# Optimization experiments

Hardware: AMD Instinct MI355X
Metric: run time of the kernel (lower is better)

The kernel has to match this reference:

```python
"""Hybrid streaming encoder trunk, one inference step: DEPTH layers run for two request groups that share every parameter array.

Layer (post-norm stream x, already LayerNorm-ed):
  proj = x @ w_in + b_in, whose columns are partitioned into
    [q_a | k_a | v_a | g_a | q_b | k_b | v_b | g_b | q_idx | k_idx | w_idx | r_a | r_b]
  branch A: stick-breaking attention (H_A heads, strictly causal per frame, no positional term) * silu(g_a)
  branch B: DSA sparse attention (indexer top-k over chunk-admissible keys, gathered multi-query softmax
            attention with the shared T5 relative-position bias) * silu(g_b)
  merged = sigmoid(r_a) * (y_a @ w_proj_a) + sigmoid(r_b) * (y_b @ w_proj_b)
  x <- LayerNorm(ALPHA * x + merged @ w_out)            (DeepNorm post-norm)

Inputs:
  x_prompt (BATCH, SEQ, D_MODEL), x_sample (DEC_BATCH, DEC_SEQ, D_MODEL)
  cache_sb_k, cache_sb_v   (DEPTH, DEC_BATCH, PAST_LEN, H_A, HD_A)
  cache_dsa_k, cache_dsa_v (DEPTH, DEC_BATCH, PAST_LEN, HD_B)
  cache_idx_k              (DEPTH, DEC_BATCH, PAST_LEN, D_IDX)
  weights: ln_in_g, ln_in_b (D_MODEL,); w_in (DEPTH, D_MODEL, D_IN); b_in (DEPTH, D_IN);
           w_proj_a (DEPTH, W_A, D_MODEL); w_proj_b (DEPTH, W_B, D_MODEL); w_out (DEPTH, D_MODEL, D_MODEL);
           ln_g, ln_b (DEPTH, D_MODEL); rel_bias (N_BUCKETS, H_B) shared by all layers.
Returns the tuple
  (y_prompt (BATCH, SEQ, D_MODEL), y_sample (DEC_BATCH, DEC_SEQ, D_MODEL),
   new_sb_k_p, new_sb_v_p (DEPTH, BATCH, SEQ, H_A, HD_A), new_dsa_k_p, new_dsa_v_p (DEPTH, BATCH, SEQ, HD_B),
   new_idx_k_p (DEPTH, BATCH, SEQ, D_IDX),
   new_sb_k_s, new_sb_v_s (DEPTH, DEC_BATCH, DEC_SEQ, H_A, HD_A), new_dsa_k_s, new_dsa_v_s (DEPTH, DEC_BATCH, DEC_SEQ, HD_B),
   new_idx_k_s (DEPTH, DEC_BATCH, DEC_SEQ, D_IDX))
"""
import math
import jax, jax.numpy as jnp
from jax import lax
import numpy as np

D_MODEL = 1024
BATCH = 32
SEQ = 2048
DEPTH = 4
DEC_BATCH = 8
DEC_SEQ = 64
PAST_LEN = 1024

CHUNK = 64
Q_BLOCK = 128
H_A = 8
HD_A = 64
W_A = H_A * HD_A
H_B = 8
HD_B = 64
W_B = H_B * HD_B
H_IDX = 8
D_IDX = 64
MAX_SELECT = 256
N_BUCKETS = 32
MAX_DISTANCE = 128
LN_EPS = 1e-5
ALPHA = (2 * DEPTH) ** 0.25
BETA = (8 * DEPTH) ** -0.25
SB_SCALE = HD_A ** -0.5
ATT_SCALE = HD_B ** -0.5
SPLIT_SIZES = (W_A, W_A, W_A, W_A, W_B, HD_B, HD_B, W_B, H_IDX * D_IDX, D_IDX, H_IDX, D_MODEL, D_MODEL)
D_IN = 4 * W_A + 2 * W_B + 2 * HD_B + H_IDX * D_IDX + D_IDX + H_IDX + 2 * D_MODEL


def layer_norm(x, g, b):
    xf = x.astype(jnp.float32)
    mu = jnp.mean(xf, axis=-1, keepdims=True)
    var = jnp.mean(jnp.square(xf - mu), axis=-1, keepdims=True)
    return ((xf - mu) * lax.rsqrt(var + LN_EPS) * g + b).astype(x.dtype)


def t5_bucket(rel):
    '''Bidirectional T5 bucket of rel = key_pos - query_pos (int32).'''
    half = N_BUCKETS // 2
    max_exact = half // 2
    n = jnp.abs(rel)
    n_f = jnp.maximum(n, 1).astype(jnp.float32)
    large = max_exact + (jnp.log(n_f / max_exact) / math.log(MAX_DISTANCE / max_exact)
                         * (half - max_exact)).astype(jnp.int32)
    large = jnp.minimum(large, half - 1)
    return jnp.where(rel > 0, half, 0) + jnp.where(n < max_exact, n, large)


def stick_breaking(q, k, v, q_pos, k_pos):
    '''q (B,T,H,d), k/v (B,L,H,d) -> (B,T,H,d).
    A[t,s] = sigmoid(z_ts) * prod_{s<j<t} (1 - sigmoid(z_tj)), s < t, in log space.'''
    z = jnp.einsum('bthd,bshd->bhts', q, k).astype(jnp.float32) * SB_SCALE
    before = k_pos[None, :] < q_pos[:, None]
    log_keep = jnp.where(before, jax.nn.log_sigmoid(-z), 0.0)
    later = lax.cumsum(log_keep, axis=3, reverse=True) - log_keep
    a = jnp.where(before, jnp.exp(jax.nn.log_sigmoid(z) + later), 0.0)
    return jnp.einsum('bhts,bshd->bthd', a.astype(v.dtype), v)


def sparse_attention(q, k, v, q_idx, w_idx, k_idx, q_pos, k_pos, rel_bias, n_select):
    '''DSA: q (B,T,H_B,HD_B), k/v (B,L,HD_B), q_idx (B,T,H_IDX,D_IDX), w_idx (B,T,H_IDX), k_idx (B,L,D_IDX).'''
    admissible = (k_pos[None, :] // CHUNK) <= (q_pos[:, None] // CHUNK)
    head_scores = jax.nn.relu(jnp.einsum('bthi,bsi->bths', q_idx, k_idx).astype(jnp.float32))
    index_score = jnp.einsum('bth,bths->bts', w_idx.astype(jnp.float32), head_scores)
    index_score = jnp.where(admissible[None], index_score, -jnp.inf)
    _, sel = lax.top_k(index_score, n_select)
    sel_pos = k_pos[sel]
    valid = (sel_pos // CHUNK) <= (q_pos[None, :, None] // CHUNK)
    gather = jax.vmap(lambda rows, idx: rows[idx])
    k_sel = gather(k, sel)
    v_sel = gather(v, sel)
    logits = jnp.einsum('bthd,btkd->bhtk', q, k_sel).astype(jnp.float32) * ATT_SCALE
    bias = rel_bias[t5_bucket(sel_pos - q_pos[None, :, None])]
    logits = logits + jnp.moveaxis(bias, 3, 1).astype(jnp.float32)
    logits = jnp.where(valid[:, None], logits, -jnp.inf)
    p = jax.nn.softmax(logits, axis=-1)
    return jnp.einsum('bhtk,btkd->bthd', p.astype(v.dtype), v_sel)


def _to_blocks(a):
    b, t = a.shape[:2]
    return jnp.moveaxis(a.reshape(b, t // Q_BLOCK, Q_BLOCK, *a.shape[2:]), 1, 0)


def _from_blocks(a):
    a = jnp.moveaxis(a, 0, 1)
    return a.reshape(a.shape[0], a.shape[1] * a.shape[2], *a.shape[3:])


def _blockwise(fn, q_arrays, q_pos):
    '''Apply fn to 128-query blocks (keys stay whole).'''
    xs = tuple(_to_blocks(a) for a in q_arrays) + (q_pos.reshape(-1, Q_BLOCK),)
    return _from_blocks(lax.map(lambda args: fn(*args), xs))


def _split_points():
    return [int(c) for c in np.cumsum(SPLIT_SIZES)[:-1]]


def trunk_layer(x, past, q_pos, k_pos, blocked, n_select, w_in, b_in, w_pa, w_pb, w_out, ln_g, ln_b, rel_bias):
    b, t, _ = x.shape
    proj = x @ w_in + b_in
    (q_a, k_a, v_a, g_a, q_b, k_b, v_b, g_b, q_i, k_i, w_i, r_a, r_b) = jnp.split(proj, _split_points(), axis=-1)
    q_a = q_a.reshape(b, t, H_A, HD_A)
    k_a = k_a.reshape(b, t, H_A, HD_A)
    v_a = v_a.reshape(b, t, H_A, HD_A)
    q_b = q_b.reshape(b, t, H_B, HD_B)
    q_i = q_i.reshape(b, t, H_IDX, D_IDX)
    new_rows = (k_a, v_a, k_b, v_b, k_i)
    if past is not None:
        k_a, v_a, k_b, v_b, k_i = (jnp.concatenate([p, n], axis=1) for p, n in zip(past, new_rows))
    if blocked:
        y_a = _blockwise(lambda qa, qp: stick_breaking(qa, k_a, v_a, qp, k_pos), (q_a,), q_pos)
        y_b = _blockwise(lambda qb, qi, wi, qp: sparse_attention(qb, k_b, v_b, qi, wi, k_i, qp, k_pos, rel_bias, n_select),
                         (q_b, q_i, w_i), q_pos)
    else:
        y_a = stick_breaking(q_a, k_a, v_a, q_pos, k_pos)
        y_b = sparse_attention(q_b, k_b, v_b, q_i, w_i, k_i, q_pos, k_pos, rel_bias, n_select)
    y_a = y_a.reshape(b, t, W_A) * jax.nn.silu(g_a)
    y_b = y_b.reshape(b, t, W_B) * jax.nn.silu(g_b)
    merged = jax.nn.sigmoid(r_a) * (y_a @ w_pa) + jax.nn.sigmoid(r_b) * (y_b @ w_pb)
    x = layer_norm(ALPHA * x + merged @ w_out, ln_g, ln_b)
    return x, new_rows


def setup_inputs(seed: int = 0) -> dict:
    key = jax.random.key(seed)
    ks = jax.random.split(key, 18)
    nrm = jax.random.normal
    f32 = jnp.float32
    col_scale = jnp.concatenate([jnp.full((n,), s, f32) for n, s in zip(
        SPLIT_SIZES, (1.0, 1.0, BETA, 1.0, 1.0, 1.0, BETA, 1.0, 1.0, 1.0, 1.0, 1.0, 1.0))])
    return {
        'x_prompt': nrm(ks[0], (BATCH, SEQ, D_MODEL), f32),
        'x_sample': nrm(ks[1], (DEC_BATCH, DEC_SEQ, D_MODEL), f32),
        'cache_sb_k': nrm(ks[2], (DEPTH, DEC_BATCH, PAST_LEN, H_A, HD_A), f32),
        'cache_sb_v': BETA * nrm(ks[3], (DEPTH, DEC_BATCH, PAST_LEN, H_A, HD_A), f32),
        'cache_dsa_k': nrm(ks[4], (DEPTH, DEC_BATCH, PAST_LEN, HD_B), f32),
        'cache_dsa_v': BETA * nrm(ks[5], (DEPTH, DEC_BATCH, PAST_LEN, HD_B), f32),
        'cache_idx_k': nrm(ks[6], (DEPTH, DEC_BATCH, PAST_LEN, D_IDX), f32),
        'ln_in_g': 1.0 + 0.02 * nrm(ks[7], (D_MODEL,), f32),
        'ln_in_b': 0.02 * nrm(ks[8], (D_MODEL,), f32),
        'w_in': nrm(ks[9], (DEPTH, D_MODEL, D_IN), f32) * (D_MODEL ** -0.5) * col_scale,
        'b_in': 0.02 * nrm(ks[10], (DEPTH, D_IN), f32),
        'w_proj_a': nrm(ks[11], (DEPTH, W_A, D_MODEL), f32) * (W_A ** -0.5),
        'w_proj_b': nrm(ks[12], (DEPTH, W_B, D_MODEL), f32) * (W_B ** -0.5),
        'w_out': nrm(ks[13], (DEPTH, D_MODEL, D_MODEL), f32) * (D_MODEL ** -0.5) * BETA,
        'ln_g': 1.0 + 0.02 * nrm(ks[14], (DEPTH, D_MODEL), f32),
        'ln_b': 0.02 * nrm(ks[15], (DEPTH, D_MODEL), f32),
        'rel_bias': 0.2 * nrm(ks[16], (N_BUCKETS, H_B), f32),
    }


def reference(x_prompt, x_sample, cache_sb_k, cache_sb_v, cache_dsa_k, cache_dsa_v, cache_idx_k,
              ln_in_g, ln_in_b, w_in, b_in, w_proj_a, w_proj_b, w_out, ln_g, ln_b, rel_bias):
    seq = x_prompt.shape[1]
    dec_seq = x_sample.shape[1]
    past_len = cache_sb_k.shape[2]
    pos_prompt = jnp.arange(seq, dtype=jnp.int32)
    pos_keys_s = jnp.arange(past_len + dec_seq, dtype=jnp.int32)
    pos_query_s = pos_keys_s[past_len:]
    n_sel_prompt = min(MAX_SELECT, seq // 4)
    n_sel_sample = min(MAX_SELECT, (past_len + dec_seq) // 4)
    hp = layer_norm(x_prompt, ln_in_g, ln_in_b)
    hs = layer_norm(x_sample, ln_in_g, ln_in_b)
    rows_p, rows_s = [], []
    for layer in range(DEPTH):
        weights = (w_in[layer], b_in[layer], w_proj_a[layer], w_proj_b[layer], w_out[layer],
                   ln_g[layer], ln_b[layer], rel_bias)
        hp, new_p = trunk_layer(hp, None, pos_prompt, pos_prompt, True, n_sel_prompt, *weights)
        past = (cache_sb_k[layer], cache_sb_v[layer], cache_dsa_k[layer], cache_dsa_v[layer], cache_idx_k[layer])
        hs, new_s = trunk_layer(hs, past, pos_query_s, pos_keys_s, False, n_sel_sample, *weights)
        rows_p.append(new_p)
        rows_s.append(new_s)
    new_sb_k_p, new_sb_v_p, new_dsa_k_p, new_dsa_v_p, new_idx_k_p = (jnp.stack(r) for r in zip(*rows_p))
    new_sb_k_s, new_sb_v_s, new_dsa_k_s, new_dsa_v_s, new_idx_k_s = (jnp.stack(r) for r in zip(*rows_s))
    return (hp, hs, new_sb_k_p, new_sb_v_p, new_dsa_k_p, new_dsa_v_p, new_idx_k_p,
            new_sb_k_s, new_sb_v_s, new_dsa_k_s, new_dsa_v_s, new_idx_k_s)
```

## Files before the change

### kernel.hip

```cpp
#include <hip/hip_runtime.h>
#include <hip/hip_cooperative_groups.h>
#include <cstdio>
#include <type_traits>
namespace cg = cooperative_groups;

#ifndef USE_COOP
#define USE_COOP 1
#endif

#define DI __device__ __forceinline__
typedef unsigned short bf16_t;
using bf16x8 = __attribute__((ext_vector_type(8))) short;
using bf16x4 = __attribute__((ext_vector_type(4))) short;
using f32x4  = __attribute__((ext_vector_type(4))) float;

constexpr int D_MODEL = 1024, BATCH = 32, SEQ = 2048, DEPTH = 4, DEC_BATCH = 8, DEC_SEQ = 64, PAST = 1024, LS = 1088;
constexpr int MP = BATCH * SEQ;
constexpr int MS = DEC_BATCH * DEC_SEQ;
constexpr int MT = MP + MS;
constexpr int D_IN = 5832, D_INP = 5888;
constexpr float LN_EPS = 1e-5f;
constexpr float ALPHA = 1.681792830507429f;
constexpr float SB_SCALE = 0.125f, ATT_SCALE = 0.125f;
constexpr int NTHREADS = 512, NWAVES = 8;
// ... 401 lines not shown
              const f32x4 v = acc[ai][bj][m][n] + bp[n];
              if (nt < 8) {
                const int c = (nt - 4) * 128 + ct;
                *reinterpret_cast<f32x4*>(p.out + (GRP ? O_KAS : O_KAP) + orow * 512 + c) = v;
                bf16_t* kd = GRP ? (reinterpret_cast<bf16_t*>(p.ws + OFF_KAS)) + ((size_t)bb * LS + tt) * 512 + c : (reinterpret_cast<bf16_t*>(p.ws + OFF_KAP)) + (size_t)row * 512 + c;
                st4(kd, pack4v(v));
              } else if (nt < 12) {
                const int c = (nt - 8) * 128 + ct;
                *reinterpret_cast<f32x4*>(p.out + (GRP ? O_VAS : O_VAP) + orow * 512 + c) = v;
                bf16_t* vd = (GRP ? (reinterpret_cast<bf16_t*>(p.ws + OFF_VATS)) : (reinterpret_cast<bf16_t*>(p.ws + OFF_VATP))) + ((size_t)bb * 512 + c) * T + tt;
                vd[0] = f2bf(v[0]); vd[T] = f2bf(v[1]); vd[2 * T] = f2bf(v[2]); vd[3 * T] = f2bf(v[3]);
              } else if (nt == 20) {
                if (wc < 2) {
                  *reinterpret_cast<f32x4*>(p.out + (GRP ? O_KBS : O_KBP) + orow * 64 + ct) = v;
                  st4((GRP ? (reinterpret_cast<bf16_t*>(p.ws + OFF_KBS)) : (reinterpret_cast<bf16_t*>(p.ws + OFF_KBP))) + ((size_t)bb * T + tt) * 64 + ct, pack4v(v));
                } else {
                  const int c = ct - 64;
                  *reinterpret_cast<f32x4*>(p.out + (GRP ? O_VBS : O_VBP) + orow * 64 + c) = v;
                  bf16_t* vd = (GRP ? (reinterpret_cast<bf16_t*>(p.ws + OFF_VBTS)) : (reinterpret_cast<bf16_t*>(p.ws + OFF_VBTP))) + ((size_t)bb * 64 + c) * T + tt;
                  vd[0] = f2bf(v[0]); vd[T] = f2bf(v[1]); vd[2 * T] = f2bf(v[2]); vd[3 * T] = f2bf(v[3]);
                }
              } else {
                if (wc < 2) {
                  *reinterpret_cast<f32x4*>(p.out + (GRP ? O_KIS : O_KIP) + orow * 64 + ct) = v;
                  st4((GRP ? (reinterpret_cast<bf16_t*>(p.ws + OFF_KIS)) : (reinterpret_cast<bf16_t*>(p.ws + OFF_KIP))) + ((size_t)bb * T + tt) * 64 + ct, pack4v(v));
                } else if (ct < 72) {
                  *reinterpret_cast<f32x4*>((reinterpret_cast<float*>(p.ws + OFF_WI)) + (size_t)row * 8 + (ct - 64)) = v;
                }
              }
            }
          }
      }
    }
  }
  DI void operator()(const f32x4 (&acc)[2][2][4][2], const pg8::Unit& u, int wr, int wc, int fr, int fq) const {
    if (u.pm < MP / 256) run<0>(acc, u, wr, wc, fr, fq); else run<1>(acc, u, wr, wc, fr, fq);
  }
};

template <int MODE>
struct EpiTail {
  static constexpr bool PERM = false, AFTER_DRAIN = false, MIDK = (MODE == 0);
  const Params& p;
  DI void mid(f32x4 (&acc)[2][2][4][2], const pg8::Unit& u, int wr, int wc, int fr, int fq) const {
#pragma unroll
    for (int ai = 0; ai < 2; ++ai)
#pragma unroll
      for (int m = 0; m < 4; ++m) {
        int row = u.pm * 256 + 128 * ai + 64 * wr + 16 * m + fr;
        asm volatile("" : "+v"(row));
#pragma unroll
        for (int bj = 0; bj < 2; ++bj)
#pragma unroll
          for (int n = 0; n < 2; ++n) {
            const size_t idx = (size_t)row * 1024 + u.pn * 256 + 128 * bj + 32 * wc + 16 * n + 4 * fq;
            const unsigned ga = *reinterpret_cast<const unsigned*>(reinterpret_cast<const unsigned char*>(p.ws + OFF_RA) + idx);
            const unsigned gb = *reinterpret_cast<const unsigned*>(reinterpret_cast<const unsigned char*>(p.ws + OFF_RB) + idx);
#pragma unroll
            for (int j = 0; j < 4; ++j) {
              const unsigned a8 = (ga >> (8 * j)) & 255u, b8 = (gb >> (8 * j)) & 255u;
              acc[ai][bj][m][n][j] *= (float)a8 * __builtin_amdgcn_rcpf((float)(b8 > 1u ? b8 : 1u));
            }
          }
        asm volatile("" ::: "memory");
      }
  }
  DI void operator()(const f32x4 (&acc)[2][2][4][2], const pg8::Unit& u, int wr, int wc, int fr, int fq) const {
    bf16_t* MERGED = (reinterpret_cast<bf16_t*>(p.ws + OFF_GA));
#pragma unroll
    for (int ai = 0; ai < 2; ++ai)
#pragma unroll
      for (int m = 0; m < 4; ++m) {
        const int row = u.pm * 256 + 128 * ai + 64 * wr + 16 * m + fr;
#pragma unroll
        for (int bj = 0; bj < 2; ++bj)
#pragma unroll
          for (int n = 0; n < 2; ++n) {
            const size_t idx = (size_t)row * 1024 + u.pn * 256 + 128 * bj + 32 * wc + 16 * n + 4 * fq;
            const f32x4 a = acc[ai][bj][m][n];
            if (MODE == 0) {
              const unsigned g = *reinterpret_cast<const unsigned*>(reinterpret_cast<const unsigned char*>(p.ws + OFF_RB) + idx);
              const float k = 1.f / 255.f;
              st4(MERGED + idx, pack4((float)(g & 255u) * k * a[0], (float)((g >> 8) & 255u) * k * a[1], (float)((g >> 16) & 255u) * k * a[2], (float)(g >> 24) * k * a[3]));
            } else {
              f32x4 x = *reinterpret_cast<const f32x4*>(p.out + idx);
              x = x * ALPHA + a;
              *reinterpret_cast<f32x4*>(p.out + idx) = x;
            }
          }
      }
  }
};

DI void phase_proj(const Params& p, int layer, char* smem) {
  {
    const float* bin = p.b_in + (size_t)layer * D_IN;
    float* bl = reinterpret_cast<float*>(smem + 131072);
    for (int i = otid(); i < D_INP; i += NTHREADS) bl[i] = (i < 3784) ? bin[i] : (i < 3840 ? 0.f : bin[i - 56]);
    __syncthreads();
  }
  pg8::Gemm g{(reinterpret_cast<bf16_t*>(p.ws + OFF_XB)), (reinterpret_cast<bf16_t*>(p.ws + OFF_WINT)), MT, D_INP, 1024};
  pg8::StaticOrder S; S.init(MT, D_INP, osg(gridDim.x), osg(blockIdx.x));
  EpiProj E{p, layer, (const __attribute__((address_space(3))) float*)(smem + 131072)};
  pg8::gemm_phase<EpiProj, pg8::StaticOrder>((PG8_LAS unsigned char*)smem, g, S, E);
}
DI void phase_merge(const Params& p, char* smem) {
  pg8::Gemm g{(reinterpret_cast<bf16_t*>(p.ws + OFF_QAB)), (reinterpret_cast<bf16_t*>(p.ws + OFF_WPAT)), MT, 1024, 1024};
  pg8::StaticOrder S; S.init(MT, 1024, osg(gridDim.x), osg(blockIdx.x));
  EpiTail<0> E{p};
  pg8::gemm_phase<EpiTail<0>, pg8::StaticOrder>((PG8_LAS unsigned char*)smem, g, S, E);
}
DI void phase_out(const Params& p, char* smem) {
  pg8::Gemm g{(reinterpret_cast<bf16_t*>(p.ws + OFF_GA)), (reinterpret_cast<bf16_t*>(p.ws + OFF_WOUTT)), MT, 1024, 1024};
  pg8::StaticOrder S; S.init(MT, 1024, osg(gridDim.x), osg(blockIdx.x));
  EpiTail<2> E{p};
  pg8::gemm_phase<EpiTail<2>, pg8::StaticOrder>((PG8_LAS unsigned char*)smem, g, S, E);
}

template <int grp>
DI void sb_item(const Params& p, int b, int h, int t0) {
  const int tid = otid(), w = tid >> 6, lane = tid & 63, c = lane & 15, q4 = lane >> 4;
  const int T = grp ? LS : SEQ;
  const int qpos0 = grp ? PAST + t0 : t0;
  const int m0 = grp ? MP + b * DEC_SEQ + t0 : b * SEQ + t0;
  const bf16_t* Kb = (grp ? (reinterpret_cast<bf16_t*>(p.ws + OFF_KAS)) : (reinterpret_cast<bf16_t*>(p.ws + OFF_KAP))) + (size_t)b * T * 512 + h * 64;
  const bf16_t* VTb = (grp ? (reinterpret_cast<bf16_t*>(p.ws + OFF_VATS)) : (reinterpret_cast<bf16_t*>(p.ws + OFF_VATP))) + (size_t)(b * 8 + h) * 64 * T;
  const bf16_t* qp = (reinterpret_cast<bf16_t*>(p.ws + OFF_QAB)) + (size_t)(m0 + c) * 1024 + h * 64 + q4 * 8;
  const bf16x8 qf0 = ld8(qp), qf1 = ld8(qp + 32);
  const int qpos = qpos0 + c;
  float R = 0.f;
  f32x4 O[4];
#pragma unroll
  for (int dt = 0; dt < 4; ++dt) O[dt] = f32x4{0.f, 0.f, 0.f, 0.f};
  bf16x8 kfA[2][2], vfA[4], kfB[2][2], vfB[4];
  auto loadkv = [&](int kb, bf16x8 (&kf)[2][2], bf16x8 (&vf)[4]) {
    const int s0 = kb * 32;
#pragma unroll
    for (int kt = 0; kt < 2; ++kt) { const bf16_t* kp = Kb + (size_t)(s0 + 16 * kt + c) * 512 + q4 * 8; kf[kt][0] = ld8(kp); kf[kt][1] = ld8(kp + 32); }
#pragma unroll
    for (int dt = 0; dt < 4; ++dt) {
      const bf16_t* vp = VTb + (size_t)(16 * dt + c) * T + s0 + 4 * q4;
      bf16x4 lo = ld4(vp), hi = ld4(vp + 16);
      vf[dt] = __builtin_shufflevector(lo, hi, 0, 1, 2, 3, 4, 5, 6, 7);
    }
  };
  auto comp = [&](int kb, const bf16x8 (&kf)[2][2], const bf16x8 (&vf)[4]) -> bool {
    const int s0 = kb * 32;
    f32x4 z[2];
#pragma unroll
    for (int kt = 0; kt < 2; ++kt) {
      z[kt] = mfma16(kf[kt][0], qf0, f32x4{0.f, 0.f, 0.f, 0.f});
      z[kt] = mfma16(kf[kt][1], qf1, z[kt]);
    }
    float lk[2][4], ls[2][4]; bool bf[2][4];
#pragma unroll
    for (int kt = 0; kt < 2; ++kt)
#pragma unroll
      for (int r = 0; r < 4; ++r) {
        const int key = s0 + 16 * kt + 4 * q4 + r;
        const bool before = key < qpos;
        const float zz = z[kt][r] * SB_SCALE;
        const float sp = fmaxf(zz, 0.f) + __logf(1.f + __expf(-fabsf(zz)));
        bf[kt][r] = before; lk[kt][r] = before ? -sp : 0.f; ls[kt][r] = zz - sp;
      }
    const float T1 = (lk[1][0] + lk[1][1]) + (lk[1][2] + lk[1][3]);
    const float T0 = (lk[0][0] + lk[0][1]) + (lk[0][2] + lk[0][3]);
    const F2 x1 = swap16(T1), x0 = swap16(T0);
    const float p1 = x1.lo + x1.hi, p0 = x0.lo + x0.hi;
    const F2 y1 = swap32(p1), y0 = swap32(p0);
    const float H1 = ((q4 & 1) ? 0.f : x1.hi) + ((q4 & 2) ? 0.f : y1.hi);
    const float H0 = ((q4 & 1) ? 0.f : x0.hi) + ((q4 & 2) ? 0.f : y0.hi);
    const float TT1 = y1.lo + y1.hi, TT0 = y0.lo + y0.hi;
    float a[2][4];
    { float ac = R + H1;
#pragma unroll
      for (int r = 3; r >= 0; --r) { a[1][r] = bf[1][r] ? __expf(ls[1][r] + ac) : 0.f; ac += lk[1][r]; } }
    { float ac = R + TT1 + H0;
#pragma unroll
      for (int r = 3; r >= 0; --r) { a[0][r] = bf[0][r] ? __expf(ls[0][r] + ac) : 0.f; ac += lk[0][r]; } }
    R = R + TT1 + TT0;
    const float ae[8] = {a[0][0], a[0][1], a[0][2], a[0][3], a[1][0], a[1][1], a[1][2], a[1][3]};
    const bf16x8 pf = pack8(ae);
#pragma unroll
    for (int dt = 0; dt < 4; ++dt) O[dt] = mfma16(vf[dt], pf, O[dt]);
    return __ballot(R > -50.f) == 0ull;
  };
  {
    int kb = (qpos0 + 14) >> 5;
    loadkv(kb, kfA, vfA);
    while (true) {
      if (kb >= 1) loadkv(kb - 1, kfB, vfB);
      if (comp(kb, kfA, vfA) || kb == 0) break;
      --kb;
      if (kb >= 1) loadkv(kb - 1, kfA, vfA);
      if (comp(kb, kfB, vfB) || kb == 0) break;
      --kb;
    }
  }
#pragma unroll
  for (int dt = 0; dt < 4; ++dt) {
    const size_t off = (size_t)(m0 + c) * 512 + h * 64 + dt * 16 + 4 * q4;
    const size_t offq = (size_t)(m0 + c) * 1024 + h * 64 + dt * 16 + 4 * q4;
    const bf16x4 g = ld4((reinterpret_cast<bf16_t*>(p.ws + OFF_GA)) + off);
    st4((reinterpret_cast<bf16_t*>(p.ws + OFF_QAB)) + offq, pack4(O[dt][0] * bf2f(g[0]), O[dt][1] * bf2f(g[1]), O[dt][2] * bf2f(g[2]), O[dt][3] * bf2f(g[3])));
  }
}

template <int NK>
DI void topk_round(const unsigned short* Sh, int n_adm, int half, int l32, unsigned* bmrow) {
  unsigned key[NK];
#pragma unroll
  for (int i = 0; i < NK; ++i) {
    const int s = 32 * i + l32;
    const unsigned k = Sh[s];
    key[i] = (s < n_adm) ? k : 0u;
  }
  unsigned tau = 1u; int need = 0; bool done = true;
  if (n_adm > 256) {
    tau = 0u; done = false;
    for (int bit = 15; bit >= 0; --bit) {
      const unsigned cand = tau | (1u << bit);
      int cnt = 0;
#pragma unroll
      for (int i = 0; i < NK; ++i) cnt += (key[i] >= cand) ? 1 : 0;
      cnt = hsum32(cnt);
      if (!done && cnt >= 256) tau = cand;
      if (cnt == 256) done = true;
      if (__ballot(!done) == 0ull) break;
    }
  }
  unsigned w0 = 0u, w1 = 0u;
  if (__ballot(!done) == 0ull) {
#pragma unroll
    for (int i = 0; i < NK; ++i) {
      const unsigned long long msel = __ballot(key[i] >= tau);
      const unsigned wsel = half ? (unsigned)(msel >> 32) : (unsigned)msel;
      if (i < 32) { if (l32 == i) w0 = wsel; } else { if (l32 == i - 32) w1 = wsel; }
    }
  } else {
    int cgt = 0;
#pragma unroll
    for (int i = 0; i < NK; ++i) cgt += (key[i] > tau) ? 1 : 0;
    cgt = hsum32(cgt);
    need = 256 - cgt;
    int Rk = 0; const unsigned below = (1u << l32) - 1u;
#pragma unroll
    for (int i = 0; i < NK; ++i) {
      const bool eq = key[i] == tau, gt = key[i] > tau;
      const unsigned long long me = __ballot(eq);
      const unsigned hm = half ? (unsigned)(me >> 32) : (unsigned)me;
      const int rank = Rk + __popc(hm & below);
      const bool sel = done ? (key[i] >= tau) : (gt || (eq && rank < need));
      Rk += __popc(hm);
      const unsigned long long msel = __ballot(sel);
      const unsigned wsel = half ? (unsigned)(msel >> 32) : (unsigned)msel;
      if (i < 32) { if (l32 == i) w0 = wsel; } else { if (l32 == i - 32) w1 = wsel; }
    }
  }
  bmrow[l32] = w0;
  if (NK > 32) bmrow[32 + l32] = w1;
}

template <int grp>
DI void dsa_item(const Params& p, int b, int tile32, char* smem) {
  const int tid = otid(), w = tid >> 6, lane = tid & 63, c = lane & 15, q4 = lane >> 4, half = lane >> 5, l32 = lane & 31;
  unsigned* bm = reinterpret_cast<unsigned*>(smem + LDS_BM);
  const unsigned char* btab = reinterpret_cast<const unsigned char*>(smem + LDS_BTAB);
  const float* rb = reinterpret_cast<const float*>(smem + LDS_RB);
  const int T = grp ? LS : SEQ;
  const int t0 = tile32 * 32;
  const int qpos0 = grp ? PAST + t0 : t0;
  const int m0 = grp ? MP + b * DEC_SEQ + t0 : b * SEQ + t0;
  const int n_adm = grp ? LS : ((qpos0 >> 6) + 1) * 64;
  const bf16_t* KIb = (grp ? (reinterpret_cast<bf16_t*>(p.ws + OFF_KIS)) : (reinterpret_cast<bf16_t*>(p.ws + OFF_KIP))) + (size_t)b * T * 64;
  const bf16_t* KBb = (grp ? (reinterpret_cast<bf16_t*>(p.ws + OFF_KBS)) : (reinterpret_cast<bf16_t*>(p.ws + OFF_KBP))) + (size_t)b * T * 64;
  const bf16_t* VBTb = (grp ? (reinterpret_cast<bf16_t*>(p.ws + OFF_VBTS)) : (reinterpret_cast<bf16_t*>(p.ws + OFF_VBTP))) + (size_t)b * 64 * T;

  unsigned short* S16 = reinterpret_cast<unsigned short*>(smem) + w * 8192;
  {
    const int tlA = c >> 3, hA = c & 7, tlC = q4 >> 1;
    bf16x8 af[2][2]; float4 wv[2];
#pragma unroll
    for (int pr = 0; pr < 2; ++pr) {
      const bf16_t* qip = (reinterpret_cast<bf16_t*>(p.ws + OFF_QI)) + (size_t)(m0 + 4 * w + 2 * pr + tlA) * 512 + hA * 64 + q4 * 8;
      af[pr][0] = ld8(qip); af[pr][1] = ld8(qip + 32);
      wv[pr] = *reinterpret_cast<const float4*>((reinterpret_cast<float*>(p.ws + OFF_WI)) + (size_t)(m0 + 4 * w + 2 * pr + tlC) * 8 + 4 * (q4 & 1));
    }
    const int nch = n_adm >> 6;
    char* kis = smem + LDS_KI;
    const int lrow = tid >> 3, lseg = tid & 7;
    bf16x8 pre = ld8(KIb + (size_t)lrow * 64 + lseg * 8);
    *reinterpret_cast<bf16x8*>(kis + lrow * 144 + lseg * 16) = pre;
    __syncthreads();
    for (int ch = 0; ch < nch; ++ch) {
      const bool more = ch + 1 < nch;
      if (more) pre = ld8(KIb + (size_t)((ch + 1) * 64 + lrow) * 64 + lseg * 8);
      const char* cur = kis + (ch & 1) * 9216;
#pragma unroll
      for (int u = 0; u < 4; ++u) {
        const char* rp = cur + (u * 16 + c) * 144 + q4 * 16;
        const bf16x8 b0 = *reinterpret_cast<const bf16x8*>(rp), b1 = *reinterpret_cast<const bf16x8*>(rp + 64);
#pragma unroll
        for (int pr = 0; pr < 2; ++pr) {
          f32x4 C = mfma16(af[pr][0], b0, f32x4{0.f, 0.f, 0.f, 0.f});
          C = mfma16(af[pr][1], b1, C);
          const float part = wv[pr].x * fmaxf(C[0], 0.f) + wv[pr].y * fmaxf(C[1], 0.f) + wv[pr].z * fmaxf(C[2], 0.f) + wv[pr].w * fmaxf(C[3], 0.f);
          const F2 ps = swap16(part); const float full = ps.lo + ps.hi;
          const unsigned hu = (unsigned)__builtin_bit_cast(unsigned short, (_Float16)full);
          const unsigned hk = (hu & 0x8000u) ? (~hu & 0xFFFFu) : (hu | 0x8000u);
          if ((q4 & 1) == 0) S16[(2 * pr + tlC) * 2048 + (ch * 4 + u) * 16 + c] = (unsigned short)hk;
        }
      }
      if (more) *reinterpret_cast<bf16x8*>(kis + ((ch + 1) & 1) * 9216 + lrow * 144 + lseg * 16) = pre;
      __syncthreads();
    }
  }
  for (int rnd = 0; rnd < 2; ++rnd) {
    const unsigned short* Sh = S16 + (2 * rnd + half) * 2048;
    unsigned* bmrow = bm + (4 * w + 2 * rnd + half) * 64;
    const int nreg = n_adm >> 5;
    if (nreg <= 16) topk_round<16>(Sh, n_adm, half, l32, bmrow);
    else if (nreg <= 32) topk_round<32>(Sh, n_adm, half, l32, bmrow);
    else if (nreg <= 48) topk_round<48>(Sh, n_adm, half, l32, bmrow);
    else topk_round<64>(Sh, n_adm, half, l32, bmrow);
  }
  __syncthreads();

  {
    const int tl = c >> 3, h = c & 7;
    bf16x8 qf[2][2]; int qposc[2], qrow[2], qloc[2];
#pragma unroll
    for (int ct = 0; ct < 2; ++ct) {
      qloc[ct] = 4 * w + 2 * ct + tl; qrow[ct] = m0 + qloc[ct]; qposc[ct] = qpos0 + qloc[ct];
      const bf16_t* qp = (reinterpret_cast<bf16_t*>(p.ws + OFF_QAB)) + (size_t)qrow[ct] * 1024 + 512 + h * 64 + q4 * 8;
      qf[ct][0] = ld8(qp); qf[ct][1] = ld8(qp + 32);
    }
    f32x4 O[2][4]; float mrun[2] = {-1e30f, -1e30f}, lrun[2] = {0.f, 0.f};
#pragma unroll
    for (int ct = 0; ct < 2; ++ct)
#pragma unroll
      for (int dt = 0; dt < 4; ++dt) O[ct][dt] = f32x4{0.f, 0.f, 0.f, 0.f};
    const int nkb = n_adm >> 5;
    const float farbias = rb[15 * 8 + h];
    auto compkv = [&](auto FAR, int kb, const bf16x8 (&kf)[2][2], const bf16x8 (&vf)[4]) {
      constexpr bool far = decltype(FAR)::value;
      const int s0 = kb * 32;
#pragma unroll
      for (int ct = 0; ct < 2; ++ct) {
        f32x4 z0 = mfma16(kf[0][0], qf[ct][0], f32x4{0.f, 0.f, 0.f, 0.f}); z0 = mfma16(kf[0][1], qf[ct][1], z0);
        f32x4 z1 = mfma16(kf[1][0], qf[ct][0], f32x4{0.f, 0.f, 0.f, 0.f}); z1 = mfma16(kf[1][1], qf[ct][1], z1);
        const unsigned word = bm[qloc[ct] * 64 + kb];
        float zz[8]; bool bt[8]; float bmx = -1e30f;
#pragma unroll
        for (int e = 0; e < 8; ++e) {
          const int kt = e >> 2, r = e & 3;
          const int off = 16 * kt + 4 * q4 + r;
          float bias = farbias;
          if (!far) { const int rel = s0 + off - qposc[ct]; const int bk = btab[rel + 2047]; bias = rb[bk * 8 + h]; }
          const float zv = (kt ? z1[r] : z0[r]) * ATT_SCALE + bias;
          bt[e] = (word >> off) & 1u;
          zz[e] = bt[e] ? zv : -1e30f;
          bmx = fmaxf(bmx, zz[e]);
        }
        { const F2 m16 = swap16(bmx); bmx = fmaxf(m16.lo, m16.hi); const F2 m32 = swap32(bmx); bmx = fmaxf(m32.lo, m32.hi); }
        const float mnew = fmaxf(mrun[ct], bmx);
        const float sc = __expf(mrun[ct] - mnew);
        float ps = 0.f; float pe[8];
#pragma unroll
        for (int e = 0; e < 8; ++e) { pe[e] = bt[e] ? __expf(zz[e] - mnew) : 0.f; ps += pe[e]; }
        lrun[ct] = lrun[ct] * sc + ps; mrun[ct] = mnew;
        const bf16x8 pf = pack8(pe);
#pragma unroll
        for (int dt = 0; dt < 4; ++dt) { O[ct][dt] *= sc; O[ct][dt] = mfma16(vf[dt], pf, O[ct][dt]); }
      }
    };
    int nfar = (qpos0 - 159) >= 0 ? ((qpos0 - 159) >> 5) + 1 : 0;
    nfar = nfar < nkb ? nfar : nkb;
    char* kd = smem; char* vd = smem + 18432;
    const int srow = tid >> 3, sseg = tid & 7;
    bf16x8 preK = ld8(KBb + (size_t)srow * 64 + sseg * 8);
    bf16x8 preV = ld8(VBTb + (size_t)srow * T + sseg * 8);
    *reinterpret_cast<bf16x8*>(kd + srow * 144 + sseg * 16) = preK;
    *reinterpret_cast<bf16x8*>(vd + srow * 144 + sseg * 16) = preV;
    __syncthreads();
    const int nkb2 = n_adm >> 6;
    for (int kb2 = 0; kb2 < nkb2; ++kb2) {
      const bool more = kb2 + 1 < nkb2;
      if (more) {
        preK = ld8(KBb + (size_t)((kb2 + 1) * 64 + srow) * 64 + sseg * 8);
        preV = ld8(VBTb + (size_t)srow * T + (kb2 + 1) * 64 + sseg * 8);
      }
      const char* kc = kd + (kb2 & 1) * 9216; const char* vc = vd + (kb2 & 1) * 9216;
#pragma unroll
      for (int sub = 0; sub < 2; ++sub) {
        const int kb = 2 * kb2 + sub;
        bf16x8 kf[2][2], vf[4];
#pragma unroll
        for (int kt = 0; kt < 2; ++kt)
#pragma unroll
          for (int kk = 0; kk < 2; ++kk) kf[kt][kk] = *reinterpret_cast<const bf16x8*>(kc + (32 * sub + 16 * kt + c) * 144 + kk * 64 + q4 * 16);
#pragma unroll
        for (int dt = 0; dt < 4; ++dt) {
          const char* vp = vc + (16 * dt + c) * 144 + sub * 64 + q4 * 8;
          const bf16x4 lo = *reinterpret_cast<const bf16x4*>(vp), hi = *reinterpret_cast<const bf16x4*>(vp + 32);
          vf[dt] = __builtin_shufflevector(lo, hi, 0, 1, 2, 3, 4, 5, 6, 7);
        }
        if (kb < nfar) compkv(std::true_type{}, kb, kf, vf); else compkv(std::false_type{}, kb, kf, vf);
      }
      if (more) {
        *reinterpret_cast<bf16x8*>(kd + ((kb2 + 1) & 1) * 9216 + srow * 144 + sseg * 16) = preK;
        *reinterpret_cast<bf16x8*>(vd + ((kb2 + 1) & 1) * 9216 + srow * 144 + sseg * 16) = preV;
      }
      __syncthreads();
    }
#pragma unroll
    for (int ct = 0; ct < 2; ++ct) {
      float lt = lrun[ct]; { const F2 a = swap16(lt); lt = a.lo + a.hi; const F2 b = swap32(lt); lt = b.lo + b.hi; }
      const float inv = 1.f / lt;
#pragma unroll
      for (int dt = 0; dt < 4; ++dt) {
        const size_t off = (size_t)qrow[ct] * 512 + h * 64 + dt * 16 + 4 * q4;
        const size_t offq = (size_t)qrow[ct] * 1024 + 512 + h * 64 + dt * 16 + 4 * q4;
        const bf16x4 g = ld4((reinterpret_cast<bf16_t*>(p.ws + OFF_GB)) + off);
        st4((reinterpret_cast<bf16_t*>(p.ws + OFF_QAB)) + offq, pack4(O[ct][dt][0] * inv * bf2f(g[0]), O[ct][dt][1] * inv * bf2f(g[1]), O[ct][dt][2] * inv * bf2f(g[2]), O[ct][dt][3] * inv * bf2f(g[3])));
      }
    }
  }
  __syncthreads();
}

DI void phase_attn(const Params& p, int layer, char* smem) {
  const int tid = otid();
  for (int i = tid; i < 4096; i += NTHREADS) smem[LDS_BTAB + i] = (char)(reinterpret_cast<unsigned char*>(p.ws + OFF_BTAB))[i];
  if (tid < 256) reinterpret_cast<float*>(smem + LDS_RB)[tid] = p.rel_bias[tid];
  __syncthreads();
  int* slot = reinterpret_cast<int*>(smem + LDS_SLOT);
  const int w = tid >> 6;
  const int total = 16 + 2048 + 32 + 4096;
  if (tid == 0) *slot = atomicAdd(&(reinterpret_cast<int*>(p.ws + OFF_CTR))[layer], 1);
  __syncthreads();
  int item = *slot;
  while (item < total) {
    int nxt = 0;
    if (tid == 0) nxt = atomicAdd(&(reinterpret_cast<int*>(p.ws + OFF_CTR))[layer], 1);
    if (item < 16) dsa_item<1>(p, item >> 1, item & 1, smem);
    else if (item < 2064) { const int i = item - 16; dsa_item<0>(p, i >> 6, 63 - (i & 63), smem); }
    else if (item < 2096) { const int i = item - 2064; sb_item<1>(p, i >> 2, 2 * (i & 3) + (w >> 2), (w & 3) * 16); }
    else { const int i = item - 2096; const int tile = 15 - (i >> 8), bh = i & 255; sb_item<0>(p, bh >> 3, bh & 7, tile * 128 + w * 16); }
    __syncthreads();
    if (tid == 0) *slot = nxt;
    __syncthreads();
    item = *slot;
  }
}

DI void phase_ln(const Params& p, int layer, char* smem) {
  const int tid = otid(), lane = tid & 63;
  {
    const int stride = gridDim.x * NWAVES;
    const float* g = p.ln_g + layer * 1024; const float* b = p.ln_b + layer * 1024;
    for (int row = blockIdx.x * NWAVES + (tid >> 6); row < MT; row += 2 * stride) {
      const int row2 = row + stride;
      if (row2 < MT) ln_rows2(p.out + (size_t)row * 1024, p.out + (size_t)row2 * 1024, g, b, p.out + (size_t)row * 1024, (reinterpret_cast<bf16_t*>(p.ws + OFF_XB)) + (size_t)row * 1024, p.out + (size_t)row2 * 1024, (reinterpret_cast<bf16_t*>(p.ws + OFF_XB)) + (size_t)row2 * 1024, lane);
      else ln_row_wave(p.out + (size_t)row * 1024, g, b, p.out + (size_t)row * 1024, (reinterpret_cast<bf16_t*>(p.ws + OFF_XB)) + (size_t)row * 1024, lane);
    }
  }
  if (layer + 1 < DEPTH) convert_layer(p, layer + 1, smem);
}

__global__ void __launch_bounds__(512, 2) mega_kernel(Params p) {
  extern __shared__ __attribute__((aligned(16))) char smem[];
  cg::grid_group grid = cg::this_grid();
  phase_prologue(p, smem);
  grid.sync();
  unsigned* bar = reinterpret_cast<unsigned*>((reinterpret_cast<int*>(p.ws + OFF_CTR)) + 8);
  unsigned nb = 0; const unsigned G = gridDim.x;
#pragma nounroll
  for (int l = 0; l < DEPTH; ++l) {
    phase_proj(p, l, smem);
    gbar(bar, ++nb * G);
    phase_attn(p, l, smem);
    gbar(bar, ++nb * G);
    phase_merge(p, smem);
    gbar(bar, ++nb * G);
    phase_out(p, smem);
    gbar(bar, ++nb * G);
    phase_ln(p, l, smem);
    if (l + 1 < DEPTH) gbar(bar, ++nb * G);
  }
}

#if !USE_COOP
__global__ void __launch_bounds__(512, 2) phase_kernel(Params p, int phase, int layer) {
  extern __shared__ __attribute__((aligned(16))) char smem[];
  if (phase == 0) phase_prologue(p, smem);
  else if (phase == 1) phase_proj(p, layer, smem);
  else if (phase == 2) phase_attn(p, layer, smem);
  else if (phase == 3) phase_merge(p, smem);
  else if (phase == 4) { }
  else if (phase == 5) phase_out(p, smem);
  else phase_ln(p, layer, smem);
}

#endif

extern "C" void kernel_launch(void* const* d_in, const int* in_sizes, int n_in, void* d_out, int out_size, void* d_ws, size_t ws_size, hipStream_t stream) {
  static int grid_blocks = 0;
  if (grid_blocks == 0) {
    if (n_in != 17 || out_size != OUT_TOTAL) { fprintf(stderr, "kernel_launch: unexpected shapes n_in=%d out=%d\n", n_in, out_size); grid_blocks = -1; return; }
    int dev = 0, cus = 0, per_cu = 0;
    hipGetDevice(&dev);
    hipDeviceGetAttribute(&cus, hipDeviceAttributeMultiprocessorCount, dev);
    hipFuncSetAttribute((const void*)mega_kernel, hipFuncAttributeMaxDynamicSharedMemorySize, LDS_BYTES);
#if !USE_COOP
    hipFuncSetAttribute((const void*)phase_kernel, hipFuncAttributeMaxDynamicSharedMemorySize, LDS_BYTES);
#endif
    hipOccupancyMaxActiveBlocksPerMultiprocessor(&per_cu, (const void*)mega_kernel, NTHREADS, LDS_BYTES);
    if (per_cu < 1) per_cu = 1;
    if (per_cu > 1) per_cu = 1;
    grid_blocks = cus * per_cu;
    fprintf(stderr, "kernel_launch: cus=%d per_cu=%d grid=%d ws=%zu\n", cus, per_cu, grid_blocks, ws_size);
  }
  if (grid_blocks < 0) return;
  Params p{};
  p.x_prompt = (const float*)d_in[0]; p.x_sample = (const float*)d_in[1];
  p.c_sb_k = (const float*)d_in[2]; p.c_sb_v = (const float*)d_in[3]; p.c_dsa_k = (const float*)d_in[4]; p.c_dsa_v = (const float*)d_in[5]; p.c_idx_k = (const float*)d_in[6];
  p.ln_in_g = (const float*)d_in[7]; p.ln_in_b = (const float*)d_in[8]; p.w_in = (const float*)d_in[9]; p.b_in = (const float*)d_in[10];
  p.w_pa = (const float*)d_in[11]; p.w_pb = (const float*)d_in[12]; p.w_out = (const float*)d_in[13]; p.ln_g = (const float*)d_in[14]; p.ln_b = (const float*)d_in[15];
  p.rel_bias = (const float*)d_in[16];
  p.out = (float*)d_out;
  p.ws = (char*)d_ws;
  if (OFF_END > ws_size) { fprintf(stderr, "kernel_launch: workspace too small: need %zu have %zu\n", (size_t)OFF_END, ws_size); return; }
#if USE_COOP
  void* args[] = {&p};
  hipError_t e = hipLaunchCooperativeKernel((const void*)mega_kernel, dim3(grid_blocks), dim3(NTHREADS), args, LDS_BYTES, stream);
  if (e != hipSuccess) fprintf(stderr, "cooperative launch failed: %s (grid %d)\n", hipGetErrorString(e), grid_blocks);
#else
  hipLaunchKernelGGL(phase_kernel, dim3(grid_blocks), dim3(NTHREADS), LDS_BYTES, stream, p, 0, 0);
  for (int l = 0; l < DEPTH; ++l)
    for (int ph = 1; ph <= 6; ++ph) hipLaunchKernelGGL(phase_kernel, dim3(grid_blocks), dim3(NTHREADS), LDS_BYTES, stream, p, ph, l);
#endif
}
```

Before: 10.92 ms.

## Use lazy-rescale exp2 online softmax with MFMA row sums in DSA attention

Rewrites the sparse-attention online softmax to work in base-2 with pre-scaled logits and bias. The running max is only raised when some logit exceeds the reference by more than a threshold, which skips the per-block cross-lane max reduction and accumulator rescale in the common case. The row sum is now accumulated with an extra MFMA against a ones vector, which removes the final shuffle reduction, and masking uses bit-select instead of branches. s_setprio hints are placed around MFMA groups in the indexer and attention loops. Lazy rescaling risks exp2 overflow or precision loss if logits grow a lot between rescales, and the initial reference max of -100 is a tuning assumption.

```diff
diff --git a/kernel.hip b/kernel.hip
--- a/kernel.hip
+++ b/kernel.hip
@@ -727,8 +727,10 @@
         const bf16x8 b0 = *reinterpret_cast<const bf16x8*>(rp), b1 = *reinterpret_cast<const bf16x8*>(rp + 64);
 #pragma unroll
         for (int pr = 0; pr < 2; ++pr) {
+          __builtin_amdgcn_s_setprio(1);
           f32x4 C = mfma16(af[pr][0], b0, f32x4{0.f, 0.f, 0.f, 0.f});
           C = mfma16(af[pr][1], b1, C);
+          __builtin_amdgcn_s_setprio(0);
           const float part = wv[pr].x * fmaxf(C[0], 0.f) + wv[pr].y * fmaxf(C[1], 0.f) + wv[pr].z * fmaxf(C[2], 0.f) + wv[pr].w * fmaxf(C[3], 0.f);
           const F2 ps = swap16(part); const float full = ps.lo + ps.hi;
           const unsigned hu = (unsigned)__builtin_bit_cast(unsigned short, (_Float16)full);
@@ -760,43 +762,56 @@
       const bf16_t* qp = (reinterpret_cast<bf16_t*>(p.ws + OFF_QAB)) + (size_t)qrow[ct] * 1024 + 512 + h * 64 + q4 * 8;
       qf[ct][0] = ld8(qp); qf[ct][1] = ld8(qp + 32);
     }
-    f32x4 O[2][4]; float mrun[2] = {-1e30f, -1e30f}, lrun[2] = {0.f, 0.f};
+    f32x4 O[2][4]; float mrun[2] = {-100.f, -100.f}; f32x4 L[2] = {f32x4{0.f, 0.f, 0.f, 0.f}, f32x4{0.f, 0.f, 0.f, 0.f}};
+    bf16x8 ones; for (int e = 0; e < 8; ++e) ones[e] = (short)0x3F80;
 #pragma unroll
     for (int ct = 0; ct < 2; ++ct)
 #pragma unroll
       for (int dt = 0; dt < 4; ++dt) O[ct][dt] = f32x4{0.f, 0.f, 0.f, 0.f};
     const int nkb = n_adm >> 5;
-    const float farbias = rb[15 * 8 + h];
+    constexpr float LOG2E = 1.4426950408889634f;
+    const float farbias = rb[15 * 8 + h] * LOG2E;
     auto compkv = [&](auto FAR, int kb, const bf16x8 (&kf)[2][2], const bf16x8 (&vf)[4]) {
       constexpr bool far = decltype(FAR)::value;
       const int s0 = kb * 32;
 #pragma unroll
       for (int ct = 0; ct < 2; ++ct) {
+        __builtin_amdgcn_s_setprio(1);
         f32x4 z0 = mfma16(kf[0][0], qf[ct][0], f32x4{0.f, 0.f, 0.f, 0.f}); z0 = mfma16(kf[0][1], qf[ct][1], z0);
         f32x4 z1 = mfma16(kf[1][0], qf[ct][0], f32x4{0.f, 0.f, 0.f, 0.f}); z1 = mfma16(kf[1][1], qf[ct][1], z1);
-        const unsigned word = bm[qloc[ct] * 64 + kb];
-        float zz[8]; bool bt[8]; float bmx = -1e30f;
+        __builtin_amdgcn_s_setprio(0);
+        const unsigned word = bm[qloc[ct] * 64 + kb] >> (4 * q4);
+        const float mref = mrun[ct];
+        const float fb = farbias - mref;
+        float pe[8]; float bmx = -1e30f;
 #pragma unroll
         for (int e = 0; e < 8; ++e) {
           const int kt = e >> 2, r = e & 3;
-          const int off = 16 * kt + 4 * q4 + r;
-          float bias = farbias;
-          if (!far) { const int rel = s0 + off - qposc[ct]; const int bk = btab[rel + 2047]; bias = rb[bk * 8 + h]; }
-          const float zv = (kt ? z1[r] : z0[r]) * ATT_SCALE + bias;
-          bt[e] = (word >> off) & 1u;
-          zz[e] = bt[e] ? zv : -1e30f;
-          bmx = fmaxf(bmx, zz[e]);
+          float bsh = fb;
+          if (!far) { const int rel = s0 + 16 * kt + 4 * q4 + r - qposc[ct]; const int bk = btab[rel + 2047]; bsh = rb[bk * 8 + h] * LOG2E - mref; }
+          const float zv = (kt ? z1[r] : z0[r]) * (ATT_SCALE * LOG2E) + bsh;
+          const unsigned sgn = (unsigned)__builtin_amdgcn_sbfe((int)word, 16 * kt + r, 1);
+          pe[e] = __uint_as_float((__float_as_uint(zv) & sgn) | (0xF149F2CAu & ~sgn));
+          bmx = fmaxf(bmx, pe[e]);
         }
-        { const F2 m16 = swap16(bmx); bmx = fmaxf(m16.lo, m16.hi); const F2 m32 = swap32(bmx); bmx = fmaxf(m32.lo, m32.hi); }
-        const float mnew = fmaxf(mrun[ct], bmx);
-        const float sc = __expf(mrun[ct] - mnew);
-        float ps = 0.f; float pe[8];
-#pragma unroll
-        for (int e = 0; e < 8; ++e) { pe[e] = bt[e] ? __expf(zz[e] - mnew) : 0.f; ps += pe[e]; }
-        lrun[ct] = lrun[ct] * sc + ps; mrun[ct] = mnew;
+        if (__ballot(bmx > 8.f) != 0ull) {
+          { const F2 m16 = swap16(bmx); bmx = fmaxf(m16.lo, m16.hi); const F2 m32 = swap32(bmx); bmx = fmaxf(m32.lo, m32.hi); }
+          const float d = bmx > 8.f ? bmx : 0.f;
+          const float sc = __builtin_amdgcn_exp2f(-d);
+          L[ct] *= sc; mrun[ct] = mref + d;
+#pragma unroll
+          for (int dt = 0; dt < 4; ++dt) O[ct][dt] *= sc;
+#pragma unroll
+          for (int e = 0; e < 8; ++e) pe[e] -= d;
+        }
+#pragma unroll
+        for (int e = 0; e < 8; ++e) pe[e] = __builtin_amdgcn_exp2f(pe[e]);
         const bf16x8 pf = pack8(pe);
-#pragma unroll
-        for (int dt = 0; dt < 4; ++dt) { O[ct][dt] *= sc; O[ct][dt] = mfma16(vf[dt], pf, O[ct][dt]); }
+        __builtin_amdgcn_s_setprio(1);
+        L[ct] = mfma16(ones, pf, L[ct]);
+#pragma unroll
+        for (int dt = 0; dt < 4; ++dt) O[ct][dt] = mfma16(vf[dt], pf, O[ct][dt]);
+        __builtin_amdgcn_s_setprio(0);
       }
     };
     int nfar = (qpos0 - 159) >= 0 ? ((qpos0 - 159) >> 5) + 1 : 0;
@@ -840,7 +855,7 @@
     }
 #pragma unroll
     for (int ct = 0; ct < 2; ++ct) {
-      float lt = lrun[ct]; { const F2 a = swap16(lt); lt = a.lo + a.hi; const F2 b = swap32(lt); lt = b.lo + b.hi; }
+      const float lt = L[ct][0];
       const float inv = 1.f / lt;
 #pragma unroll
       for (int dt = 0; dt < 4; ++dt) {
```

Result: no change. 10.78 ms (-1.3%).
